# Optimization experiments

Hardware: AMD Instinct MI355X
Metric: run time of the kernel (lower is better)

Reference implementation:

```python
"""Hybrid streaming encoder trunk, one inference step (DEPTH layers), two request groups sharing weights.

Each layer (macaron, Hymba-style parallel head groups):
  x += 0.5 * SwiGLU_a(RMSNorm(x))
  h  = RMSNorm(x); z = h @ w_in  (one combined projection, columns = [q | k | v | u])
       head group A: sliding-window GQA (window 128 rounded to whole chunks, chunk-causal) with
                     per-head attention sinks, QK-norm and partial rotary on first quarter of head dims
       head group B: multi-scale causal pooling mixer on u (windows 2/4/8/16 per channel group),
                     (mean - u) -> per-group linear map -> per-channel scale
  x += concat(A, B) @ w_out
  x += 0.5 * SwiGLU_b(RMSNorm(x))
  x += sigmoid(RMSNorm(x) @ w_pe_gate) * (p[i] @ w_pe_up)

Inputs:
  x_prompt (BATCH, SEQ, D_MODEL), x_sample (DEC_BATCH, DEC_SEQ, D_MODEL)
  p_prompt (DEPTH, BATCH, SEQ, 256), p_sample (DEPTH, DEC_BATCH, DEC_SEQ, 256)
  cache_k, cache_v (DEPTH, DEC_BATCH, min(WINDOW, PAST_LEN), N_KV_HEADS, HEAD_DIM): post-norm/rotary keys, values
  state_pool (DEPTH, DEC_BATCH, POOL_HIST, POOL_WIDTH): last 15 pooling-mixer input rows
  per-layer weights stacked on a leading DEPTH axis.
Output tuple:
  (y_prompt (BATCH, SEQ, D_MODEL), y_sample (DEC_BATCH, DEC_SEQ, D_MODEL),
   new_k_prompt (DEPTH, BATCH, WINDOW, N_KV_HEADS, HEAD_DIM), new_v_prompt (same),
   new_pool_prompt (DEPTH, BATCH, POOL_HIST, POOL_WIDTH),
   new_k_sample (DEPTH, DEC_BATCH, WINDOW, N_KV_HEADS, HEAD_DIM), new_v_sample (same),
   new_pool_sample (DEPTH, DEC_BATCH, POOL_HIST, POOL_WIDTH))
"""
import jax, jax.numpy as jnp
from jax import lax

D_MODEL = 1024
BATCH = 32
SEQ = 2048
DEPTH = 2
DEC_BATCH = 32
DEC_SEQ = 64
PAST_LEN = 4096

CHUNK = 64
PE_DIM = 256
HEAD_DIM = 64
ATTN_WIDTH = D_MODEL // 2
N_HEADS = ATTN_WIDTH // HEAD_DIM
N_KV_HEADS = max(1, N_HEADS // 4)
GQA_GROUP = N_HEADS // N_KV_HEADS
POOL_WIDTH = D_MODEL - ATTN_WIDTH
POOL_WINDOWS = (2, 4, 8, 16)
N_POOL_GROUPS = len(POOL_WINDOWS)
POOL_GROUP = POOL_WIDTH // N_POOL_GROUPS
POOL_HIST = max(POOL_WINDOWS) - 1
MIX_WIDTH = ATTN_WIDTH + POOL_WIDTH
WINDOW = 128
WIN_CHUNKS = WINDOW // CHUNK
ROPE_DIM = HEAD_DIM // 4
ROPE_THETA = 500000.0
D_FF = ((8 * D_MODEL // 3 + 255) // 256) * 256
EPS = 1e-6
NEG = -1e30
Q_COLS = N_HEADS * HEAD_DIM
KV_COLS = N_KV_HEADS * HEAD_DIM
IN_COLS = Q_COLS + 2 * KV_COLS + POOL_WIDTH


def rmsnorm(x, g):
    xf = x.astype(jnp.float32)
    y = xf * lax.rsqrt(jnp.mean(xf * xf, axis=-1, keepdims=True) + EPS)
    return (y * g.astype(jnp.float32)).astype(x.dtype)


def swiglu(h, w_in, w_out):
    gate, up = jnp.split(h @ w_in, 2, axis=-1)
    return (jax.nn.silu(gate) * up) @ w_out


def rope_partial(x, pos):
    half = ROPE_DIM // 2
    inv = jnp.power(jnp.float32(ROPE_THETA), -jnp.arange(half, dtype=jnp.float32) / half)
    ang = pos.astype(jnp.float32)[:, None] * inv[None, :]
    cos = jnp.cos(ang)[:, None, :]
    sin = jnp.sin(ang)[:, None, :]
    xf = x.astype(jnp.float32)
    x1, x2, rest = xf[..., :half], xf[..., half:ROPE_DIM], xf[..., ROPE_DIM:]
    out = jnp.concatenate([x1 * cos - x2 * sin, x2 * cos + x1 * sin, rest], axis=-1)
    return out.astype(x.dtype)


def mixer_inputs(h, w_in, q_norm, k_norm, pos):
    B, T, _ = h.shape
    z = h @ w_in
    q, k, v, u = jnp.split(z, [Q_COLS, Q_COLS + KV_COLS, Q_COLS + 2 * KV_COLS], axis=-1)
    q = rope_partial(rmsnorm(q.reshape(B, T, N_HEADS, HEAD_DIM), q_norm), pos)
    k = rope_partial(rmsnorm(k.reshape(B, T, N_KV_HEADS, HEAD_DIM), k_norm), pos)
    v = v.reshape(B, T, N_KV_HEADS, HEAD_DIM)
    return q, k, v, u


def attend(q, k, v, valid, sinks):
    B, N, Lq = q.shape[:3]
    qg = q.reshape(B, N, Lq, N_KV_HEADS, GQA_GROUP, HEAD_DIM)
    s = jnp.einsum('bnqhgd,bnshd->bnhgqs', qg, k).astype(jnp.float32) * (HEAD_DIM ** -0.5)
    s = jnp.where(valid[None, :, None, None, None, :], s, NEG)
    sink = jnp.broadcast_to(sinks.astype(jnp.float32).reshape(1, 1, N_KV_HEADS, GQA_GROUP, 1, 1),
                            s.shape[:-1] + (1,))
    pr = jax.nn.softmax(jnp.concatenate([s, sink], axis=-1), axis=-1)[..., :-1]
    o = jnp.einsum('bnhgqs,bnshd->bnqhgd', pr.astype(v.dtype), v)
    return o.reshape(B, N, Lq, ATTN_WIDTH)


def window_attn_prompt(q, k, v, sinks):
    B, T = q.shape[:2]
    NC = T // CHUNK
    pad = WIN_CHUNKS * CHUNK

    def band(x):
        xp = jnp.pad(x, ((0, 0), (pad, 0), (0, 0), (0, 0)))
        xc = xp.reshape(B, NC + WIN_CHUNKS, CHUNK, N_KV_HEADS, HEAD_DIM)
        return jnp.concatenate([xc[:, j:j + NC] for j in range(WIN_CHUNKS + 1)], axis=2)

    kb, vb = band(k), band(v)
    key_pos = (jnp.arange(NC)[:, None] * CHUNK - pad
               + jnp.arange((WIN_CHUNKS + 1) * CHUNK)[None, :])
    o = attend(q.reshape(B, NC, CHUNK, N_HEADS, HEAD_DIM), kb, vb, key_pos >= 0, sinks)
    return o.reshape(B, T, ATTN_WIDTH)


def window_attn_cached(q, k_all, v_all, sinks):
    B, T = q.shape[:2]
    Lk = k_all.shape[1]
    o = attend(q[:, None], k_all[:, None], v_all[:, None], jnp.ones((1, Lk), dtype=bool), sinks)
    return o.reshape(B, T, ATTN_WIDTH)


def pool_mix(u_ext, pos, w_pool, pool_scale):
    B = u_ext.shape[0]
    T = pos.shape[0]
    uf = u_ext.astype(jnp.float32)
    cs = jnp.concatenate([jnp.zeros_like(uf[:, :1]), lax.cumsum(uf, axis=1)], axis=1)
    end = cs[:, POOL_HIST + 1:]
    means = []
    for gi, w in enumerate(POOL_WINDOWS):
        sl = slice(gi * POOL_GROUP, (gi + 1) * POOL_GROUP)
        start = cs[:, POOL_HIST + 1 - w:POOL_HIST + 1 - w + T, sl]
        cnt = jnp.minimum(pos + 1, w).astype(jnp.float32)[:, None]
        means.append((end[..., sl] - start) / cnt)
    d = (jnp.concatenate(means, axis=-1) - uf[:, POOL_HIST:]).astype(u_ext.dtype)
    d = d.reshape(B, T, N_POOL_GROUPS, POOL_GROUP)
    y = jnp.einsum('btgc,gcd->btgd', d, w_pool).reshape(B, T, POOL_WIDTH)
    return y * pool_scale


def run_layer(x, pe, pos, k_hist, v_hist, u_hist, wts, i):
    x = x + 0.5 * swiglu(rmsnorm(x, wts['norm_ffa'][i]), wts['w_ffa_in'][i], wts['w_ffa_out'][i])
    h = rmsnorm(x, wts['norm_mix'][i])
    q, k, v, u = mixer_inputs(h, wts['w_in'][i], wts['q_norm'][i], wts['k_norm'][i], pos)
    if k_hist is None:
        a = window_attn_prompt(q, k, v, wts['sinks'][i])
        k_all, v_all = k, v
        u_ext = jnp.pad(u, ((0, 0), (POOL_HIST, 0), (0, 0)))
    else:
        k_all = jnp.concatenate([k_hist, k], axis=1)
        v_all = jnp.concatenate([v_hist, v], axis=1)
        a = window_attn_cached(q, k_all, v_all, wts['sinks'][i])
        u_ext = jnp.concatenate([u_hist, u], axis=1)
    m = pool_mix(u_ext, pos, wts['w_pool'][i], wts['pool_scale'][i])
    x = x + jnp.concatenate([a, m], axis=-1) @ wts['w_out'][i]
    x = x + 0.5 * swiglu(rmsnorm(x, wts['norm_ffb'][i]), wts['w_ffb_in'][i], wts['w_ffb_out'][i])
    gate = jax.nn.sigmoid(rmsnorm(x, wts['norm_pe'][i]) @ wts['w_pe_gate'][i])
    x = x + gate * (pe @ wts['w_pe_up'][i])
    return x, k_all[:, -WINDOW:], v_all[:, -WINDOW:], u_ext[:, -POOL_HIST:]


def setup_inputs(seed: int = 0) -> dict:
    key = jax.random.key(seed)
    ks = iter(jax.random.split(key, 32))

    def nrm(shape, scale):
        return jax.random.normal(next(ks), shape, jnp.float32) * scale

    win_rows = min(WINDOW, PAST_LEN)
    return {
        "x_prompt": nrm((BATCH, SEQ, D_MODEL), 1.0),
        "x_sample": nrm((DEC_BATCH, DEC_SEQ, D_MODEL), 1.0),
        "p_prompt": nrm((DEPTH, BATCH, SEQ, PE_DIM), 1.0),
        "p_sample": nrm((DEPTH, DEC_BATCH, DEC_SEQ, PE_DIM), 1.0),
        "cache_k": nrm((DEPTH, DEC_BATCH, win_rows, N_KV_HEADS, HEAD_DIM), 1.0),
        "cache_v": nrm((DEPTH, DEC_BATCH, win_rows, N_KV_HEADS, HEAD_DIM), 1.0),
        "state_pool": nrm((DEPTH, DEC_BATCH, POOL_HIST, POOL_WIDTH), 1.0),
        "norm_ffa": 1.0 + nrm((DEPTH, D_MODEL), 0.05),
        "w_ffa_in": nrm((DEPTH, D_MODEL, 2 * D_FF), D_MODEL ** -0.5),
        "w_ffa_out": nrm((DEPTH, D_FF, D_MODEL), D_FF ** -0.5),
        "norm_mix": 1.0 + nrm((DEPTH, D_MODEL), 0.05),
        "w_in": nrm((DEPTH, D_MODEL, IN_COLS), D_MODEL ** -0.5),
        "q_norm": 1.0 + nrm((DEPTH, HEAD_DIM), 0.05),
        "k_norm": 1.0 + nrm((DEPTH, HEAD_DIM), 0.05),
        "sinks": nrm((DEPTH, N_HEADS), 1.0),
        "w_pool": nrm((DEPTH, N_POOL_GROUPS, POOL_GROUP, POOL_GROUP), POOL_GROUP ** -0.5),
        "pool_scale": 1.0 + nrm((DEPTH, POOL_WIDTH), 0.05),
        "w_out": nrm((DEPTH, MIX_WIDTH, D_MODEL), MIX_WIDTH ** -0.5),
        "norm_ffb": 1.0 + nrm((DEPTH, D_MODEL), 0.05),
        "w_ffb_in": nrm((DEPTH, D_MODEL, 2 * D_FF), D_MODEL ** -0.5),
        "w_ffb_out": nrm((DEPTH, D_FF, D_MODEL), D_FF ** -0.5),
        "norm_pe": 1.0 + nrm((DEPTH, D_MODEL), 0.05),
        "w_pe_gate": nrm((DEPTH, D_MODEL, D_MODEL), D_MODEL ** -0.5),
        "w_pe_up": nrm((DEPTH, PE_DIM, D_MODEL), PE_DIM ** -0.5),
    }


def reference(x_prompt, x_sample, p_prompt, p_sample, cache_k, cache_v, state_pool,
              norm_ffa, w_ffa_in, w_ffa_out, norm_mix, w_in, q_norm, k_norm, sinks,
              w_pool, pool_scale, w_out, norm_ffb, w_ffb_in, w_ffb_out,
              norm_pe, w_pe_gate, w_pe_up):
    wts = dict(norm_ffa=norm_ffa, w_ffa_in=w_ffa_in, w_ffa_out=w_ffa_out,
               norm_mix=norm_mix, w_in=w_in, q_norm=q_norm, k_norm=k_norm, sinks=sinks,
               w_pool=w_pool, pool_scale=pool_scale, w_out=w_out,
               norm_ffb=norm_ffb, w_ffb_in=w_ffb_in, w_ffb_out=w_ffb_out,
               norm_pe=norm_pe, w_pe_gate=w_pe_gate, w_pe_up=w_pe_up)
    pos_p = jnp.arange(x_prompt.shape[1], dtype=jnp.int32)
    pos_s = PAST_LEN + jnp.arange(x_sample.shape[1], dtype=jnp.int32)
    xp, xs = x_prompt, x_sample
    kp, vp, up, ksm, vsm, usm = [], [], [], [], [], []
    for i in range(DEPTH):
        xp, k1, v1, u1 = run_layer(xp, p_prompt[i], pos_p, None, None, None, wts, i)
        xs, k2, v2, u2 = run_layer(xs, p_sample[i], pos_s, cache_k[i], cache_v[i], state_pool[i], wts, i)
        kp.append(k1); vp.append(v1); up.append(u1)
        ksm.append(k2); vsm.append(v2); usm.append(u2)
    return (xp, xs, jnp.stack(kp), jnp.stack(vp), jnp.stack(up),
            jnp.stack(ksm), jnp.stack(vsm), jnp.stack(usm))
```

## Files before the change

kernel.hip:

```cpp
#include <hip/hip_runtime.h>
#include <hip/hip_cooperative_groups.h>
#include <cstdio>
#include <cstdint>
namespace cg = cooperative_groups;
namespace pg8 {
#define PG8_LAS __attribute__((address_space(3)))
typedef unsigned short bf16_t;
typedef short bf16x8 __attribute__((ext_vector_type(8)));
typedef float f32x4 __attribute__((ext_vector_type(4)));
typedef unsigned u32x4 __attribute__((ext_vector_type(4)));
constexpr int BM = 256, BK = 64, HALF = 128, HTB = HALF * BK * 2  , STAGE_BYTES = 8 * HTB, NXCD = 8, WGM = 8;

__host__ __device__ __forceinline__ int lds_byte(int r, int c) { const int st = (r >> 4) * 2 + (c >> 5), rr = r & 15, cc = c & 31, ob = rr * 64 + cc * 2; return st * 1024 + (ob ^ (((ob >> 9) & 1) << 5)); }
__host__ __device__ __forceinline__ void stage_rc(int b, int& R, int& C) { const int st = b / 1024, sb = b % 1024, swz = sb ^ (((sb >> 9) & 1) << 5); R = (st >> 1) * 16 + swz / 64; C = (st & 1) * 32 + (swz % 64) / 2; }
__host__ __device__ __forceinline__ int perm32(int rho) { const int n = rho >> 4, i = rho & 15; return 8 * (i >> 2) + 4 * n + (i & 3); }

struct Unit { int pm, pn; };
struct Gemm { const bf16_t* A; const bf16_t* Bt; int M, N, K; };

struct StaticOrder {
    int nM, nN, nwg, G, c;
    __host__ __device__ void init(int M, int N, int G_, int c_) { nM = M / BM; nN = N / BM; nwg = nM * nN; G = G_; c = c_; }
    __host__ __device__ bool next(int i, Unit& u) const {
        const long L = (long)i * G + c; if (L >= nwg) return false;
        int wgid = (int)L; { const int q = nwg / NXCD, r = nwg % NXCD, xcd = wgid % NXCD, off = wgid / NXCD; wgid = (xcd < r ? xcd * (q + 1) : r * (q + 1) + (xcd - r) * q) + off; }
        const int nig = WGM * nN, gid = wgid / nig, fm = gid * WGM, gsz = (nM - fm) < WGM ? (nM - fm) : WGM;
        u.pm = fm + ((wgid % nig) % gsz); u.pn = (wgid % nig) / gsz; return true;
    }
    __device__ __forceinline__ void a_ready(const Unit&) const {}
    __device__ __forceinline__ void done(const Unit&) const {}
};
__device__ __forceinline__ unsigned cvt_pk_bf16(float lo, float hi) { unsigned r; asm volatile("v_cvt_pk_bf16_f32 %0, %1, %2" : "=v"(r) : "v"(lo), "v"(hi)); return r; }
typedef float f32x2 __attribute__((ext_vector_type(2)));
template <class Epi, class Sched, bool ALIGN_EPI = false, bool SP2 = false>
__device__ __forceinline__ void gemm_phase(PG8_LAS unsigned char* lds, const Gemm g, const Sched& S, const Epi& E) {
    int tid_ = threadIdx.x; asm volatile("" : "+v"(tid_));
    const int tid = tid_, wid = __builtin_amdgcn_readfirstlane(tid >> 6), lane = tid & 63, wr = wid >> 2, wc = wid & 3, fr = lane & 15, fq = lane >> 4;
    const int K = g.K, nt = K / BK;
    unsigned voffA[2], voffB[2];
#pragma unroll
    for (int i = 0; i < 2; ++i) { int R, C; stage_rc(tid * 16 + i * 8192, R, C); const int Rb = Epi::PERM ? ((R & ~31) + perm32(R & 31)) : R;
        voffA[i] = (unsigned)(R * K + C) * 2u; voffB[i] = (unsigned)(Rb * K + C) * 2u; }
    const size_t kstep = (size_t)(BK * 2);
    const size_t hstep = (size_t)HALF * K * 2;
    const size_t tstep = 2 * hstep;
    const unsigned ldsw = (unsigned)wid * 1024u;
    const int aoff = lds_byte(wr * 64 + fr, fq * 8), boff = lds_byte(wc * 32 + fr, fq * 8);
#define PG8_SA(b, h) (((b) * 2 + (h)) * HTB)
#define PG8_SB(b, h) ((4 + (b) * 2 + (h)) * HTB)
#define PG8_STAGE(bufoff, gbase, voff) do { _Pragma("unroll") for (int _i = 0; _i < 2; ++_i) \
        __builtin_amdgcn_global_load_lds((const unsigned*)((const char*)(gbase) + (voff)[_i]), (PG8_LAS unsigned*)(lds + (bufoff) + ldsw + _i * 8192), 16, 0, 0); } while (0)
#define PG8_LDA(dst, b, h) do { _Pragma("unroll") for (int m = 0; m < 4; ++m) _Pragma("unroll") for (int k = 0; k < 2; ++k) dst[m][k] = *(const PG8_LAS bf16x8*)(lds + PG8_SA(b, h) + aoff + m * 2048 + k * 1024); } while (0)
#define PG8_LDB(dst, b, h) do { _Pragma("unroll") for (int n = 0; n < 2; ++n) _Pragma("unroll") for (int k = 0; k < 2; ++k) dst[n][k] = *(const PG8_LAS bf16x8*)(lds + PG8_SB(b, h) + boff + n * 2048 + k * 1024); } while (0)
#define PG8_MMA(ai, bj, At, Bt) do { __builtin_amdgcn_s_setprio(1); _Pragma("unroll") for (int m = 0; m < 4; ++m) _Pragma("unroll") for (int n = 0; n < 2; ++n) _Pragma("unroll") for (int k = 0; k < 2; ++k) \
        acc[ai][bj][m][n] = __builtin_amdgcn_mfma_f32_16x16x32_bf16(Bt[n][k], At[m][k], acc[ai][bj][m][n], 0, 0, 0); __builtin_amdgcn_s_setprio(0); } while (0)
#define PG8_WAIT_V(n) asm volatile("s_waitcnt vmcnt(" #n ")" ::: "memory")
#define PG8_WAIT_L(n) asm volatile("s_waitcnt lgkmcnt(" #n ")" ::: "memory")
#define PG8_BAR __builtin_amdgcn_s_barrier()
#define PG8_SCHED __builtin_amdgcn_sched_barrier(0)
    Unit cur, nxt; int ui = 0;
    if (!S.next(0, cur)) return;
    f32x4 acc[2][2][4][2];
#pragma unroll
    for (int a = 0; a < 2; ++a)
#pragma unroll
        for (int b = 0; b < 2; ++b)
#pragma unroll
            for (int m = 0; m < 4; ++m)
#pragma unroll
// ... 65 lines not shown
        cur = nxt; cA = nA; cB = nB; ++ui;
        if constexpr (ALIGN_EPI) { if (wr == 1) PG8_BAR; }
    }
    PG8_WAIT_V(0);
    if constexpr (!ALIGN_EPI) { if (wr == 0) PG8_BAR; }
    PG8_BAR;
    if constexpr (Epi::AFTER_DRAIN) { E.fused(acc, cur, wr, wc, fr, fq, lds, wid, lane); S.done(cur); }
#undef PG8_SA
#undef PG8_SB
#undef PG8_STAGE
#undef PG8_LDA
#undef PG8_LDB
#undef PG8_MMA
#undef PG8_WAIT_V
#undef PG8_WAIT_L
#undef PG8_BAR
#undef PG8_SCHED
}
}

#define LAS __attribute__((address_space(3)))
using pg8::f32x4; using pg8::u32x4; using pg8::bf16_t; using pg8::bf16x8; using pg8::Unit;
typedef float f32x2 __attribute__((ext_vector_type(2)));
typedef __bf16 bf16x2_t __attribute__((ext_vector_type(2)));
typedef unsigned u32x2 __attribute__((ext_vector_type(2)));
constexpr int DM = 1024, DFF = 2816, NFF2 = 5632, NIN = 1280, PED = 256;
constexpr int MP = 65536, MS = 2048, MT = MP + MS;
constexpr int NB = 32, SEQ = 2048, DSEQ = 64, NLAYER = 2;
constexpr float EPS = 1e-6f, LOG2E = 1.4426950408889634f;
constexpr size_t MiB = 1u << 20;
constexpr size_t WL_FFA_IN = 0, WL_FFA_OUT = 11 * MiB, WL_IN = WL_FFA_OUT + 5 * MiB + MiB / 2, WL_OUT = WL_IN + 2 * MiB + MiB / 2, WL_FFB_IN = WL_OUT + 2 * MiB,
                 WL_FFB_OUT = WL_FFB_IN + 11 * MiB, WL_PEG = WL_FFB_OUT + 5 * MiB + MiB / 2, WL_PEU = WL_PEG + 2 * MiB, WL_POOL = WL_PEU + MiB / 2, WL_STRIDE = 41 * MiB;
static_assert(WL_POOL + 131072 <= WL_STRIDE, "weights map");
constexpr size_t WS_W = 0, WS_XB = 82 * MiB, WS_ACT = 214 * MiB, WS_Z = WS_ACT, WS_MIX = WS_ACT + 165 * MiB, WS_U = WS_ACT, WS_PB = 577 * MiB, WS_SSQ = 643 * MiB, WS_ROPE = 646 * MiB, WS_XB2 = 647 * MiB, WS_U2 = 779 * MiB, WS_END = 911 * MiB;
static_assert((size_t)MT * DM * 2 == 132 * MiB && (size_t)MT * DFF * 2 == 363 * MiB && (size_t)MT * NIN * 2 == 165 * MiB && (size_t)2 * MT * PED * 2 == 66 * MiB, "buffer sizes");
constexpr size_t O_Y = 0, O_KP = (size_t)MT * DM, O_VP = O_KP + 1048576, O_UP = O_VP + 1048576, O_KS = O_UP + 491520, O_VS = O_KS + 1048576, O_US = O_VS + 1048576, O_END = O_US + 491520;

struct Params {
    const float* in[24]; float* out; unsigned char* ws;
};
enum { I_XP = 0, I_XS, I_PP, I_PS, I_CK, I_CV, I_SP, I_NFFA, I_WFFA_IN, I_WFFA_OUT, I_NMIX, I_WIN, I_QN, I_KN, I_SINK, I_WPOOL, I_PSCALE, I_WOUT, I_NFFB, I_WFFB_IN, I_WFFB_OUT, I_NPE, I_WPEG, I_WPEU };

__device__ __forceinline__ unsigned pk2(float lo, float hi) { f32x2 v = {lo, hi}; bf16x2_t b = __builtin_convertvector(v, bf16x2_t); return __builtin_bit_cast(unsigned, b); }
__device__ __forceinline__ float bflo(unsigned w) { return __uint_as_float(w << 16); }
__device__ __forceinline__ float bfhi(unsigned w) { return __uint_as_float(w & 0xffff0000u); }
__device__ __forceinline__ float rstd_of(const float* ssq, int row) { return __builtin_amdgcn_rsqf(ssq[row] * (1.0f / 1024.0f) + EPS); }
__device__ __forceinline__ float silu_f(float g) { return g * __builtin_amdgcn_rcpf(1.0f + __builtin_amdgcn_exp2f(-LOG2E * g)); }
__device__ __forceinline__ float sigm_f(float g) { return __builtin_amdgcn_rcpf(1.0f + __builtin_amdgcn_exp2f(-LOG2E * g)); }
__device__ __forceinline__ float wave_sum(float v) {
#pragma unroll
    for (int o = 1; o < 64; o <<= 1) v += __shfl_xor(v, o);
    return v;
}

struct EpiSwiglu {
    static constexpr bool PERM = true, AFTER_DRAIN = false;
    bf16_t* act; const float* ssq;
    __device__ __forceinline__ void operator()(const f32x4 (&acc)[2][2][4][2], const Unit& u, int wr, int wc, int fr, int fq) const {
        const int row0 = u.pm * 256 + wr * 64 + fr, col0 = u.pn * 128 + wc * 32 + 8 * fq;
#pragma unroll
        for (int ai = 0; ai < 2; ++ai)
#pragma unroll
            for (int m = 0; m < 4; ++m) {
                const int row = row0 + ai * 128 + m * 16; const float rs = rstd_of(ssq, row);
                const f32x4 g0 = acc[ai][0][m][0] * rs, g1 = acc[ai][0][m][1] * rs, u0 = acc[ai][1][m][0] * rs, u1 = acc[ai][1][m][1] * rs;
                u32x4 w;
                w.x = pk2(silu_f(g0[0]) * u0[0], silu_f(g0[1]) * u0[1]); w.y = pk2(silu_f(g0[2]) * u0[2], silu_f(g0[3]) * u0[3]);
// ... 54 lines not shown
                if (m & 1) asm volatile("" ::: "memory");
            }
    }
};

__device__ __forceinline__ void transpose_item(const float* W, int K, int N, bf16_t* WT, const float* gk, int mode, LAS float* scr, int item, int lane) {
    const int nblk = N / 32, kb = item / nblk, nb = item % nblk, k0 = 64 * kb, n0 = 32 * nb;
    const int sc = (mode == 1) ? (((n0 >> 7) & 1) * DFF + (n0 >> 8) * 128 + (n0 & 127)) : n0;
#pragma unroll 8
    for (int i = 0; i < 32; ++i) { const int kk = 2 * i + (lane >> 5); const float gv = gk ? gk[k0 + kk] : 1.0f; scr[kk * 33 + (lane & 31)] = W[(size_t)(k0 + kk) * N + sc + (lane & 31)] * gv; }
    asm volatile("s_waitcnt lgkmcnt(0)" ::: "memory");
    const int c = lane & 7;
#pragma unroll
    for (int j = 0; j < 4; ++j) { const int n = (lane >> 3) + 8 * j; const LAS float* s = scr + (8 * c) * 33 + n;
        u32x4 o; o.x = pk2(s[0 * 33], s[1 * 33]); o.y = pk2(s[2 * 33], s[3 * 33]); o.z = pk2(s[4 * 33], s[5 * 33]); o.w = pk2(s[6 * 33], s[7 * 33]);
        *(u32x4*)(WT + (size_t)(n0 + n) * K + k0 + 8 * c) = o; }
    asm volatile("s_waitcnt lgkmcnt(0)" ::: "memory");
}
__device__ __forceinline__ float rope_inv(int i) {
    return i == 0 ? 1.0f : i == 1 ? 0.1939227432012558f : i == 2 ? 0.03760603070259094f : i == 3 ? 0.007292664609849453f : i == 4 ? 0.0014142135623842478f : i == 5 ? 0.00027424818836152554f : i == 6 ? 5.3182957344688475e-05f : 1.0313385246263351e-05f;
}
__device__ __forceinline__ void sincos_d(float angf, float& c, float& s) {
    const double a = (double)angf; const double n = __builtin_rint(a * 0.63661977236758134308);
    const double r = __builtin_fma(-n, 1.5707963267948966192, a) - n * 6.123233995736766e-17; const double r2 = r * r;
    double sp = -7.6471637318198164759e-13; sp = sp * r2 + 1.6059043836821614599e-10; sp = sp * r2 - 2.5052108385441718775e-8; sp = sp * r2 + 2.7557319223985890653e-6; sp = sp * r2 - 1.9841269841269841270e-4; sp = sp * r2 + 8.3333333333333333333e-3; sp = sp * r2 - 1.6666666666666666667e-1;
    const double sn = r + r * r2 * sp;
    double cp = 4.7794773323873852974e-14; cp = cp * r2 - 1.1470745597729724714e-11; cp = cp * r2 + 2.0876756987868098979e-9; cp = cp * r2 - 2.7557319223985890653e-7; cp = cp * r2 + 2.4801587301587301587e-5; cp = cp * r2 - 1.3888888888888888889e-3; cp = cp * r2 + 4.1666666666666666667e-2; cp = cp * r2 - 0.5;
    const double cs = 1.0 + r2 * cp;
    const int q = ((int)n) & 3;
    const double cc = (q == 0) ? cs : (q == 1) ? -sn : (q == 2) ? -cs : sn;
    const double ss = (q == 0) ? sn : (q == 1) ? cs : (q == 2) ? -sn : -cs;
    c = (float)cc; s = (float)ss;
}
__device__ __forceinline__ void prologue(const Params& p, LAS unsigned char* L) {
    const int tid = threadIdx.x, lane = tid & 63, wave = __builtin_amdgcn_readfirstlane(tid >> 6);
    const int G = gridDim.x, gw = blockIdx.x * 8 + wave, NGW = G * 8; const int gt = blockIdx.x * 512 + tid, NGT = G * 512;
    LAS float* scr = (LAS float*)(L + wave * 16384);
    unsigned char* ws = p.ws;
    constexpr int I_FI = 16 * 176, I_FO = 44 * 32, I_IN = 16 * 40, I_O = 16 * 32, I_PG = 16 * 32, I_PU = 4 * 32;
    constexpr int PER_LAYER = 2 * I_FI + 2 * I_FO + I_IN + I_O + I_PG + I_PU;
    for (int it = gw; it < NLAYER * PER_LAYER; it += NGW) {
        const int l = it / PER_LAYER; int r = it % PER_LAYER; unsigned char* wl = ws + WS_W + (size_t)l * WL_STRIDE;
        if (r < I_FI) { transpose_item(p.in[I_WFFA_IN] + (size_t)l * DM * NFF2, DM, NFF2, (bf16_t*)(wl + WL_FFA_IN), p.in[I_NFFA] + l * DM, 1, scr, r, lane); continue; } r -= I_FI;
        if (r < I_FI) { transpose_item(p.in[I_WFFB_IN] + (size_t)l * DM * NFF2, DM, NFF2, (bf16_t*)(wl + WL_FFB_IN), p.in[I_NFFB] + l * DM, 1, scr, r, lane); continue; } r -= I_FI;
        if (r < I_FO) { transpose_item(p.in[I_WFFA_OUT] + (size_t)l * DFF * DM, DFF, DM, (bf16_t*)(wl + WL_FFA_OUT), nullptr, 0, scr, r, lane); continue; } r -= I_FO;
        if (r < I_FO) { transpose_item(p.in[I_WFFB_OUT] + (size_t)l * DFF * DM, DFF, DM, (bf16_t*)(wl + WL_FFB_OUT), nullptr, 0, scr, r, lane); continue; } r -= I_FO;
        if (r < I_IN) { transpose_item(p.in[I_WIN] + (size_t)l * DM * NIN, DM, NIN, (bf16_t*)(wl + WL_IN), p.in[I_NMIX] + l * DM, 0, scr, r, lane); continue; } r -= I_IN;
        if (r < I_O) { transpose_item(p.in[I_WOUT] + (size_t)l * DM * DM, DM, DM, (bf16_t*)(wl + WL_OUT), nullptr, 0, scr, r, lane); continue; } r -= I_O;
        if (r < I_PG) { transpose_item(p.in[I_WPEG] + (size_t)l * DM * DM, DM, DM, (bf16_t*)(wl + WL_PEG), p.in[I_NPE] + l * DM, 0, scr, r, lane); continue; } r -= I_PG;
        transpose_item(p.in[I_WPEU] + (size_t)l * PED * DM, PED, DM, (bf16_t*)(wl + WL_PEU), nullptr, 0, scr, r, lane);
    }
    for (int t = gt; t < NLAYER * 4 * 128 * 16; t += NGT) {
        const int ko = t & 15, n = (t >> 4) & 127, g = (t >> 11) & 3, l = t >> 13;
        const float* src = p.in[I_WPOOL] + ((size_t)(l * 4 + g) * 128 + 8 * ko) * 128 + n; const float sc = p.in[I_PSCALE][l * 512 + g * 128 + n];
        u32x4 o; o.x = pk2(src[0] * sc, src[128] * sc); o.y = pk2(src[256] * sc, src[384] * sc); o.z = pk2(src[512] * sc, src[640] * sc); o.w = pk2(src[768] * sc, src[896] * sc);
        *(u32x4*)((bf16_t*)(ws + WS_W + (size_t)l * WL_STRIDE + WL_POOL) + ((size_t)g * 128 + n) * 128 + 8 * ko) = o;
    }
    bf16_t* xb = (bf16_t*)(ws + WS_XB); float* ssq = (float*)(ws + WS_SSQ);
    for (int m = gw; m < MT; m += NGW) {
        const float* xr = (m < MP) ? p.in[I_XP] + (size_t)m * DM : p.in[I_XS] + (size_t)(m - MP) * DM;
        f32x4 v[4]; float s = 0.f;
#pragma unroll
        for (int j = 0; j < 4; ++j) { v[j] = *((const f32x4*)xr + lane + 64 * j); s += (v[j][0] * v[j][0] + v[j][1] * v[j][1]) + (v[j][2] * v[j][2] + v[j][3] * v[j][3]); }
        s = wave_sum(s);
#pragma unroll
        for (int j = 0; j < 4; ++j) { u32x2 o; o.x = pk2(v[j][0], v[j][1]); o.y = pk2(v[j][2], v[j][3]); *((u32x2*)(xb + (size_t)m * DM) + lane + 64 * j) = o; }
        if (lane == 0) ssq[m] = s;
    }
// ... 23 lines not shown
__device__ __forceinline__ void unpack8(u32x4 w, float* v) { v[0] = bflo(w.x); v[1] = bfhi(w.x); v[2] = bflo(w.y); v[3] = bfhi(w.y); v[4] = bflo(w.z); v[5] = bfhi(w.z); v[6] = bflo(w.w); v[7] = bfhi(w.w); }

template <int W> __device__ __forceinline__ void pool_stage(const Params& p, const bf16_t* z, int layer, bool is_s, int b, int c, int tok0, int g, int half, int lane, LAS unsigned char* L) {
    const int oct = lane & 15, tq = lane >> 4, c0 = 128 * g + 8 * oct, t0 = 32 * half + 8 * tq;
    const float* sp = p.in[I_SP] + ((size_t)layer * NB + b) * 15 * 512 + c0;
    u32x4 raw[W + 7];
#pragma unroll
    for (int j = 0; j < W + 7; ++j) {
        const int t = t0 - (W - 1) + j;
        u32x4 r = {0u, 0u, 0u, 0u};
        if (t >= 0 || (!is_s && c * 64 + t >= 0)) r = *(const u32x4*)(z + (size_t)(tok0 + t) * NIN + 768 + c0);
        else if (is_s) { const f32x4 a = *(const f32x4*)(sp + (15 + t) * 512), bb = *(const f32x4*)(sp + (15 + t) * 512 + 4); r.x = pk2(a[0], a[1]); r.y = pk2(a[2], a[3]); r.z = pk2(bb[0], bb[1]); r.w = pk2(bb[2], bb[3]); }
        raw[j] = r;
    }
    float sum[8];
#pragma unroll
    for (int i = 0; i < 8; ++i) sum[i] = 0.f;
#pragma unroll
    for (int j = 0; j < W - 1; ++j) { float u[8]; unpack8(raw[j], u);
#pragma unroll
        for (int i = 0; i < 8; ++i) sum[i] += u[i]; }
#pragma unroll
    for (int ti = 0; ti < 8; ++ti) {
        const int t = t0 + ti; float u[8], ul[8], d[8]; unpack8(raw[W - 1 + ti], u); unpack8(raw[ti], ul);
        const int cnt = is_s ? W : min(c * 64 + t + 1, W); const float rc = 1.0f / (float)cnt;
#pragma unroll
        for (int i = 0; i < 8; ++i) { sum[i] += u[i]; d[i] = sum[i] * rc - u[i]; sum[i] -= ul[i]; }
        *(LAS bf16x8*)(L + (t * DROW + c0) * 2) = pack8(d);
        if (t >= 49 && (is_s || c == 31)) { float* o = p.out + (is_s ? O_US : O_UP) + (((size_t)layer * NB + b) * 15 + (t - 49)) * 512 + c0;
            *(f32x4*)o = (f32x4){u[0], u[1], u[2], u[3]}; *(f32x4*)(o + 4) = (f32x4){u[4], u[5], u[6], u[7]}; }
    }
}

__device__ __forceinline__ void mixer_unit(const Params& p, int layer, int cu, LAS unsigned char* L) {
    int tid_ = threadIdx.x; asm volatile("" : "+v"(tid_));
    const int tid = tid_, lane = tid & 63, wave = __builtin_amdgcn_readfirstlane(tid >> 6);
    const bool is_s = cu >= 1024;
    const int b = is_s ? cu - 1024 : (cu >> 5), c = is_s ? 0 : (cu & 31);
    const int tok0 = is_s ? MP + b * 64 : b * SEQ + c * 64;
    const int kstart = is_s ? 0 : (c >= 2 ? 0 : (2 - c) * 64);
    const int pidx0 = is_s ? 2048 : c * 64;
    const bf16_t* z = (const bf16_t*)(p.ws + WS_Z); bf16_t* mix = (bf16_t*)(p.ws + WS_MIX);
    const float* rope = (const float*)(p.ws + WS_ROPE);
    const int q16 = lane & 15, quad = lane >> 4, h = wave, kvhq = h >> 2;
    const int piece = tid & 31, rsub = tid >> 5, sub = piece & 7, kvh = (piece >> 3) & 1; const bool isK = piece < 16;
    const int klo = is_s ? 128 : kstart, npass = (192 - klo) >> 4;
    u32x4 raw[12], qraw[4][2];
#pragma unroll
    for (int ps = 0; ps < 12; ++ps) if (ps < npass) raw[ps] = *(const u32x4*)(z + (size_t)(tok0 + klo + 16 * ps + rsub - 128) * NIN + 512 + piece * 8);
    if (is_s) {
#pragma unroll 1
        for (int ps = 0; ps < 8; ++ps) {
            const int kk = 16 * ps + rsub; const size_t o = ((((size_t)layer * NB + b) * 128 + kk) * 2 + kvh) * 64 + sub * 8;
            const float* src = (isK ? p.in[I_CK] : p.in[I_CV]) + o;
            const f32x4 a0 = *(const f32x4*)src, a1 = *(const f32x4*)(src + 4);
            float v[8] = {a0[0], a0[1], a0[2], a0[3], a1[0], a1[1], a1[2], a1[3]};
            *(LAS bf16x8*)(L + (isK ? LK_OFF : LV_OFF) + ((kvh * 192 + kk) * KROW + sub * 8) * 2) = pack8(v);
            if (kk >= 64) { float* dst = p.out + (isK ? O_KS : O_VS) + ((((size_t)layer * NB + b) * 128 + (kk - 64)) * 2 + kvh) * 64 + sub * 8; *(f32x4*)dst = a0; *(f32x4*)(dst + 4) = a1; }
        }
    }
    {
        float kn[8];
#pragma unroll
        for (int i = 0; i < 8; ++i) kn[i] = p.in[I_KN][layer * 64 + sub * 8 + i];
#pragma unroll
        for (int ps = 0; ps < 12; ++ps) if (ps < npass) {
            const int kk = klo + 16 * ps + rsub;
            float v[8]; unpack8(raw[ps], v);
// ... 115 lines not shown
        const int g = wave >> 1, half = wave & 1;
        if (g == 0) pool_stage<2>(p, z, layer, is_s, b, c, tok0, g, half, lane, L);
        else if (g == 1) pool_stage<4>(p, z, layer, is_s, b, c, tok0, g, half, lane, L);
        else if (g == 2) pool_stage<8>(p, z, layer, is_s, b, c, tok0, g, half, lane, L);
        else pool_stage<16>(p, z, layer, is_s, b, c, tok0, g, half, lane, L);
    }
    __syncthreads();
    {
        const int g = wave >> 1, th = wave & 1;
        bf16x8 dfr[2][4];
#pragma unroll
        for (int tb = 0; tb < 2; ++tb)
#pragma unroll
            for (int ks = 0; ks < 4; ++ks) dfr[tb][ks] = *(const LAS bf16x8*)(L + ((32 * th + 16 * tb + q16) * DROW + 128 * g + 32 * ks + 8 * quad) * 2);
        const bf16_t* wp = (const bf16_t*)(p.ws + WS_W + (size_t)layer * WL_STRIDE + WL_POOL) + (size_t)g * 128 * 128;
#pragma unroll 2
        for (int nt = 0; nt < 8; ++nt) {
            bf16x8 wf[4];
#pragma unroll
            for (int ks = 0; ks < 4; ++ks) wf[ks] = *(const bf16x8*)(wp + (16 * nt + q16) * 128 + 32 * ks + 8 * quad);
#pragma unroll
            for (int tb = 0; tb < 2; ++tb) {
                f32x4 o = (f32x4){0.f, 0.f, 0.f, 0.f};
#pragma unroll
                for (int ks = 0; ks < 4; ++ks) o = __builtin_amdgcn_mfma_f32_16x16x32_bf16(wf[ks], dfr[tb][ks], o, 0, 0, 0);
                u32x2 ww; ww.x = pk2(o[0], o[1]); ww.y = pk2(o[2], o[3]);
                *(u32x2*)(mix + (size_t)(tok0 + 32 * th + 16 * tb + q16) * DM + 512 + 128 * g + 16 * nt + 4 * quad) = ww;
            }
        }
    }
    __syncthreads();
}

constexpr int LDS_BYTES = 131072 + 4096;
__global__ void __launch_bounds__(512, 2) hymba_fwd(Params p) {
    extern __shared__ __attribute__((aligned(16))) unsigned char lds_raw[];
    LAS unsigned char* L = (LAS unsigned char*)lds_raw;
    cg::grid_group grid = cg::this_grid();
#define PHASE_VARS size_t oz_ = 0; int ly = layer; asm volatile("" : "+s"(oz_), "+s"(ly)); unsigned char* ws = p.ws + oz_; bf16_t* xb = (bf16_t*)(ws + WS_XB); bf16_t* act = (bf16_t*)(ws + WS_ACT); bf16_t* zb = (bf16_t*)(ws + WS_Z); bf16_t* mixb = (bf16_t*)(ws + WS_MIX); bf16_t* ub = (bf16_t*)(ws + WS_U); \
        float* xres = p.out + O_Y; unsigned char* wl = ws + WS_W + (size_t)ly * WL_STRIDE; float* sq = (float*)(ws + WS_SSQ) + (size_t)ly * 4 * MT; (void)xb; (void)act; (void)zb; (void)mixb; (void)ub; (void)xres; (void)wl; (void)sq;
    const int G = gridDim.x, c = blockIdx.x;
    prologue(p, L);
    grid.sync();
#pragma unroll 1
    for (int layer = 0; layer < NLAYER; ++layer) {
        { PHASE_VARS pg8::Gemm g{ly == 0 ? xb : (const bf16_t*)(ws + WS_XB2), (const bf16_t*)(wl + WL_FFA_IN), MT, NFF2, DM}; pg8::StaticOrder S; S.init(MT, NFF2, G, c); EpiSwiglu E{act, sq};
          pg8::gemm_phase<EpiSwiglu, pg8::StaticOrder, true, true>(L, g, S, E); }
        grid.sync();
        { PHASE_VARS pg8::Gemm g{act, (const bf16_t*)(wl + WL_FFA_OUT), MT, DM, DFF}; pg8::StaticOrder S; S.init(MT, DM, G, c);
          EpiResid<0> E{ly == 0 ? xb : (const bf16_t*)(ws + WS_XB2), xb, nullptr, sq + MT, 0.5f, nullptr, nullptr};
          pg8::gemm_phase<EpiResid<0>, pg8::StaticOrder, true, true>(L, g, S, E); }
        grid.sync();
        { PHASE_VARS pg8::Gemm g{xb, (const bf16_t*)(wl + WL_IN), MT, NIN, DM}; pg8::StaticOrder S; S.init(MT, NIN, G, c); EpiStore E{zb, NIN, sq + MT};
          pg8::gemm_phase<EpiStore, pg8::StaticOrder, true, true>(L, g, S, E); }
        grid.sync();
#pragma unroll 1
        for (int cu = c; cu < 1056; cu += G) { const int un = (G == 256 && cu < 1024) ? ((cu & 255) << 2) + (cu >> 8) : cu; mixer_unit(p, layer, un, L); }
        grid.sync();
        { PHASE_VARS pg8::Gemm g{mixb, (const bf16_t*)(wl + WL_OUT), MT, DM, DM}; pg8::StaticOrder S; S.init(MT, DM, G, c);
          EpiResid<0> E{xb, xb, nullptr, sq + 2 * MT, 1.0f, nullptr, nullptr};
          pg8::gemm_phase<EpiResid<0>, pg8::StaticOrder, true, true>(L, g, S, E); }
        grid.sync();
        { PHASE_VARS pg8::Gemm g{xb, (const bf16_t*)(wl + WL_FFB_IN), MT, NFF2, DM}; pg8::StaticOrder S; S.init(MT, NFF2, G, c); EpiSwiglu E{act, sq + 2 * MT};
          pg8::gemm_phase<EpiSwiglu, pg8::StaticOrder, true, true>(L, g, S, E); }
        grid.sync();
        { PHASE_VARS pg8::Gemm g{act, (const bf16_t*)(wl + WL_FFB_OUT), MT, DM, DFF}; pg8::StaticOrder S; S.init(MT, DM, G, c);
          EpiResid<0> E{xb, xb, nullptr, sq + 3 * MT, 0.5f, nullptr, nullptr};
          pg8::gemm_phase<EpiResid<0>, pg8::StaticOrder, true, true>(L, g, S, E); }
        if (G == 256 ? c >= 32 : true) { PHASE_VARS pg8::Gemm g{(const bf16_t*)(ws + WS_PB) + (size_t)ly * MT * PED, (const bf16_t*)(wl + WL_PEU), MT, DM, PED}; pg8::StaticOrder S;
          if (G == 256) S.init(MT, DM, 224, c - 32); else S.init(MT, DM, G, c);
          EpiStore E{(bf16_t*)(ws + WS_U2), DM, nullptr};
          pg8::gemm_phase<EpiStore, pg8::StaticOrder, true, true>(L, g, S, E); }
        grid.sync();
        { PHASE_VARS pg8::Gemm g{xb, (const bf16_t*)(wl + WL_PEG), MT, DM, DM}; pg8::StaticOrder S; S.init(MT, DM, G, c);
          EpiResid<1> E{xb, (bf16_t*)(ws + WS_XB2), ly + 1 < NLAYER ? nullptr : xres, sq + 4 * MT, 1.0f, (const bf16_t*)(ws + WS_U2), sq + 3 * MT};
          pg8::gemm_phase<EpiResid<1>, pg8::StaticOrder, true, true>(L, g, S, E); }
        if (layer + 1 < NLAYER) grid.sync();
    }
}

extern "C" void kernel_launch(void* const* d_in, const int* in_sizes, int n_in, void* d_out, int out_size, void* d_ws, size_t ws_size, hipStream_t stream) {
    static int grid = 0;
    if (grid == 0) {
        if (n_in != 24 || in_sizes[0] != MP * DM || (size_t)out_size != O_END || ws_size < WS_END) { fprintf(stderr, "kernel_launch: unexpected shapes (n_in %d, in0 %d, out %d, ws %zu)\n", n_in, n_in > 0 ? in_sizes[0] : -1, out_size, ws_size); grid = -1; return; }
        int dev = 0, cus = 0, per_cu = 0;
        if (hipGetDevice(&dev) != hipSuccess || hipDeviceGetAttribute(&cus, hipDeviceAttributeMultiprocessorCount, dev) != hipSuccess) { grid = -1; return; }
        if (hipFuncSetAttribute((const void*)hymba_fwd, hipFuncAttributeMaxDynamicSharedMemorySize, LDS_BYTES) != hipSuccess) { fprintf(stderr, "kernel_launch: hipFuncSetAttribute failed\n"); grid = -1; return; }
        if (hipOccupancyMaxActiveBlocksPerMultiprocessor(&per_cu, (const void*)hymba_fwd, 512, LDS_BYTES) != hipSuccess || per_cu < 1) { fprintf(stderr, "kernel_launch: occupancy query says %d\n", per_cu); per_cu = 1; }
        (void)hipGetLastError();
        grid = cus * 1;
    }
    if (grid < 0) return;
    Params p{};
    for (int i = 0; i < 24; ++i) p.in[i] = (const float*)d_in[i];
    p.out = (float*)d_out; p.ws = (unsigned char*)d_ws;
    void* args[] = {&p};
    hipError_t e = hipLaunchCooperativeKernel((const void*)hymba_fwd, dim3(grid), dim3(512), args, LDS_BYTES, stream);
    if (e != hipSuccess) fprintf(stderr, "kernel_launch: cooperative launch failed: %s (grid %d)\n", hipGetErrorString(e), grid);
}
```

Before: 6.599 ms.

## Replace cooperative grid.sync with hierarchical per-XCD atomic barrier

Swaps the cooperative-groups grid.sync between GEMM and mixer phases for a custom two-level barrier. Workgroups first arrive on a counter for their own XCD, then one leader per XCD arrives on a top-level counter, with spin-waits and a timeout escape. The barrier words are zeroed by a memset before each launch. It also computes thread ids via mbcnt with a wave-uniform wave index and narrows some scheduler arithmetic to int, aiming to cut barrier latency and scalar overhead. The risks are correctness under the timeout path and the added memset launch.

```diff
diff --git a/kernel.hip b/kernel.hip
--- a/kernel.hip
+++ b/kernel.hip
@@ -3,6 +3,7 @@
 #include <cstdio>
 #include <cstdint>
 namespace cg = cooperative_groups;
+__device__ __forceinline__ int tid_of(int wv) { return wv * 64 + (int)__builtin_amdgcn_mbcnt_hi(~0u, __builtin_amdgcn_mbcnt_lo(~0u, 0u)); }
 namespace pg8 {
 #define PG8_LAS __attribute__((address_space(3)))
 typedef unsigned short bf16_t;
@@ -22,8 +23,8 @@
     int nM, nN, nwg, G, c;
     __host__ __device__ void init(int M, int N, int G_, int c_) { nM = M / BM; nN = N / BM; nwg = nM * nN; G = G_; c = c_; }
     __host__ __device__ bool next(int i, Unit& u) const {
-        const long L = (long)i * G + c; if (L >= nwg) return false;
-        int wgid = (int)L; { const int q = nwg / NXCD, r = nwg % NXCD, xcd = wgid % NXCD, off = wgid / NXCD; wgid = (xcd < r ? xcd * (q + 1) : r * (q + 1) + (xcd - r) * q) + off; }
+        const int L = i * G + c; if (L >= nwg) return false;
+        int wgid = L; { const int q = nwg / NXCD, r = nwg % NXCD, xcd = wgid % NXCD, off = wgid / NXCD; wgid = (xcd < r ? xcd * (q + 1) : r * (q + 1) + (xcd - r) * q) + off; }
         const int nig = WGM * nN, gid = wgid / nig, fm = gid * WGM, gsz = (nM - fm) < WGM ? (nM - fm) : WGM;
         u.pm = fm + ((wgid % nig) % gsz); u.pn = (wgid % nig) / gsz; return true;
     }
@@ -33,8 +34,8 @@
 __device__ __forceinline__ unsigned cvt_pk_bf16(float lo, float hi) { unsigned r; asm volatile("v_cvt_pk_bf16_f32 %0, %1, %2" : "=v"(r) : "v"(lo), "v"(hi)); return r; }
 typedef float f32x2 __attribute__((ext_vector_type(2)));
 template <class Epi, class Sched, bool ALIGN_EPI = false, bool SP2 = false>
-__device__ __forceinline__ void gemm_phase(PG8_LAS unsigned char* lds, const Gemm g, const Sched& S, const Epi& E) {
-    int tid_ = threadIdx.x; asm volatile("" : "+v"(tid_));
+__device__ __forceinline__ void gemm_phase(PG8_LAS unsigned char* lds, const Gemm g, const Sched& S, const Epi& E, int wv) {
+    int tid_ = tid_of(wv); asm volatile("" : "+v"(tid_));
     const int tid = tid_, wid = __builtin_amdgcn_readfirstlane(tid >> 6), lane = tid & 63, wr = wid >> 2, wc = wid & 3, fr = lane & 15, fq = lane >> 4;
     const int K = g.K, nt = K / BK;
     unsigned voffA[2], voffB[2];
@@ -166,7 +167,7 @@
 constexpr size_t WL_FFA_IN = 0, WL_FFA_OUT = 11 * MiB, WL_IN = WL_FFA_OUT + 5 * MiB + MiB / 2, WL_OUT = WL_IN + 2 * MiB + MiB / 2, WL_FFB_IN = WL_OUT + 2 * MiB,
                  WL_FFB_OUT = WL_FFB_IN + 11 * MiB, WL_PEG = WL_FFB_OUT + 5 * MiB + MiB / 2, WL_PEU = WL_PEG + 2 * MiB, WL_POOL = WL_PEU + MiB / 2, WL_STRIDE = 41 * MiB;
 static_assert(WL_POOL + 131072 <= WL_STRIDE, "weights map");
-constexpr size_t WS_W = 0, WS_XB = 82 * MiB, WS_ACT = 214 * MiB, WS_Z = WS_ACT, WS_MIX = WS_ACT + 165 * MiB, WS_U = WS_ACT, WS_PB = 577 * MiB, WS_SSQ = 643 * MiB, WS_ROPE = 646 * MiB, WS_XB2 = 647 * MiB, WS_U2 = 779 * MiB, WS_END = 911 * MiB;
+constexpr size_t WS_W = 0, WS_XB = 82 * MiB, WS_ACT = 214 * MiB, WS_Z = WS_ACT, WS_MIX = WS_ACT + 165 * MiB, WS_U = WS_ACT, WS_PB = 577 * MiB, WS_SSQ = 643 * MiB, WS_ROPE = 646 * MiB, WS_BAR = 646 * MiB + 512 * 1024, WS_XB2 = 647 * MiB, WS_U2 = 779 * MiB, WS_END = 911 * MiB;
 static_assert((size_t)MT * DM * 2 == 132 * MiB && (size_t)MT * DFF * 2 == 363 * MiB && (size_t)MT * NIN * 2 == 165 * MiB && (size_t)2 * MT * PED * 2 == 66 * MiB, "buffer sizes");
 constexpr size_t O_Y = 0, O_KP = (size_t)MT * DM, O_VP = O_KP + 1048576, O_UP = O_VP + 1048576, O_KS = O_UP + 491520, O_VS = O_KS + 1048576, O_US = O_VS + 1048576, O_END = O_US + 491520;
 
@@ -287,8 +288,8 @@
     const double ss = (q == 0) ? sn : (q == 1) ? cs : (q == 2) ? -sn : -cs;
     c = (float)cc; s = (float)ss;
 }
-__device__ __forceinline__ void prologue(const Params& p, LAS unsigned char* L) {
-    const int tid = threadIdx.x, lane = tid & 63, wave = __builtin_amdgcn_readfirstlane(tid >> 6);
+__device__ __forceinline__ void prologue(const Params& p, LAS unsigned char* L, int wv) {
+    const int tid = tid_of(wv), lane = tid & 63, wave = __builtin_amdgcn_readfirstlane(tid >> 6);
     const int G = gridDim.x, gw = blockIdx.x * 8 + wave, NGW = G * 8; const int gt = blockIdx.x * 512 + tid, NGT = G * 512;
     LAS float* scr = (LAS float*)(L + wave * 16384);
     unsigned char* ws = p.ws;
@@ -378,8 +379,8 @@
     }
 }
 
-__device__ __forceinline__ void mixer_unit(const Params& p, int layer, int cu, LAS unsigned char* L) {
-    int tid_ = threadIdx.x; asm volatile("" : "+v"(tid_));
+__device__ __forceinline__ void mixer_unit(const Params& p, int layer, int cu, LAS unsigned char* L, int wv) {
+    int tid_ = tid_of(wv); asm volatile("" : "+v"(tid_));
     const int tid = tid_, lane = tid & 63, wave = __builtin_amdgcn_readfirstlane(tid >> 6);
     const bool is_s = cu >= 1024;
     const int b = is_s ? cu - 1024 : (cu >> 5), c = is_s ? 0 : (cu & 31);
@@ -561,50 +562,125 @@
     __syncthreads();
 }
 
+#define XB_TMO      128
+#define XB_XCNT(j)  (256  + 64 * (j))
+#define XB_XSUB(j)  (1280 + 64 * (j))
+#define XB_XGEN(j)  (2304 + 64 * (j))
+#define XB_TOP      3328
+#define XB_TOPGEN   3392
+#define XCD_BAR_WORDS 3456
+#define XB_SPIN_CAP (1u << 18)
+
+__device__ __forceinline__ unsigned xb_ld(unsigned* p)              { return __hip_atomic_load(p, __ATOMIC_RELAXED, __HIP_MEMORY_SCOPE_AGENT); }
+__device__ __forceinline__ unsigned xb_add(unsigned* p, unsigned v) { return __hip_atomic_fetch_add(p, v, __ATOMIC_RELAXED, __HIP_MEMORY_SCOPE_AGENT); }
+__device__ __forceinline__ unsigned xb_xcc_id() { return (unsigned)__builtin_amdgcn_s_getreg((3 << 11) | 20) & 0xFu; }
+#define XB_SPIN(cond, bar) do { unsigned _sp = 0; while (cond) { __builtin_amdgcn_s_sleep(1); \
+    if ((++_sp & 255u) == 0u) { if (xb_ld(&(bar)[XB_TMO])) break; if (_sp > XB_SPIN_CAP) { atomicAdd(&(bar)[XB_TMO], 1u); break; } } } } while (0)
+
+struct XcdBarrier {
+    unsigned* bar; unsigned x;
+    volatile LAS unsigned* st;
+};
+
+__device__ __forceinline__ XcdBarrier xcd_barrier_post(unsigned* bar, volatile LAS unsigned* st) {
+    XcdBarrier b; b.bar = bar; b.x = xb_xcc_id(); b.st = st;
+    if (threadIdx.x == 0) (void)xb_add(&bar[XB_XCNT(b.x)], 1u);
+    return b;
+}
+__device__ __forceinline__ void xcd_barrier_complete(unsigned* bar, unsigned x, unsigned& nloc, unsigned& nx) {
+    const unsigned G = gridDim.x * gridDim.y * gridDim.z;
+    unsigned sum, cnt, mine, sp = 0u;
+    for (;;) {
+        sum = 0u; cnt = 0u; mine = 0u;
+#pragma unroll
+        for (unsigned j = 0; j < 16; ++j) { const unsigned c = xb_ld(&bar[XB_XCNT(j)]); sum += c; cnt += (c > 0u) ? 1u : 0u; mine = (j == x) ? c : mine; }
+        if (sum == G) break;
+        __builtin_amdgcn_s_sleep(1);
+        if ((++sp & 255u) == 0u) { if (xb_ld(&bar[XB_TMO])) break; if (sp > XB_SPIN_CAP) { atomicAdd(&bar[XB_TMO], 1u); break; } }
+    }
+    nloc = mine > 0u ? mine : 1u; nx = cnt > 0u ? cnt : 1u;
+}
+
+__device__ __forceinline__ void xcd_barrier(const XcdBarrier& b, bool t0) {
+    asm volatile("s_waitcnt vmcnt(0)" ::: "memory");
+    __syncthreads();
+    if (t0) {
+        unsigned* bar = b.bar;
+        __builtin_amdgcn_s_waitcnt(0);
+        unsigned nloc = b.st[0], nx = b.st[1];
+        if (nloc == 0u) { xcd_barrier_complete(bar, b.x, nloc, nx); b.st[0] = nloc; b.st[1] = nx; }
+        const unsigned old = xb_add(&bar[XB_XSUB(b.x)], 1u);
+        const unsigned gen = old / nloc;
+        if (old + 1u == (gen + 1u) * nloc) {
+            __builtin_amdgcn_fence(__ATOMIC_RELEASE, "agent");
+            asm volatile("s_waitcnt vmcnt(0)" ::: "memory");
+            const unsigned og = xb_add(&bar[XB_TOP], 1u);
+            const unsigned tg = og / nx;
+            if (og + 1u == (tg + 1u) * nx) xb_add(&bar[XB_TOPGEN], 1u);
+            else XB_SPIN(xb_ld(&bar[XB_TOPGEN]) == tg, bar);
+            __builtin_amdgcn_fence(__ATOMIC_ACQUIRE, "agent");
+            xb_add(&bar[XB_XGEN(b.x)], 1u);
+            asm volatile("s_waitcnt vmcnt(0)" ::: "memory");
+        } else {
+            XB_SPIN(xb_ld(&bar[XB_XGEN(b.x)]) == gen, bar);
+            __builtin_amdgcn_fence(__ATOMIC_ACQUIRE, "agent");
+            asm volatile("s_waitcnt vmcnt(0)" ::: "memory");
+        }
+    }
+    __syncthreads();
+}
+
 constexpr int LDS_BYTES = 131072 + 4096;
 __global__ void __launch_bounds__(512, 2) hymba_fwd(Params p) {
     extern __shared__ __attribute__((aligned(16))) unsigned char lds_raw[];
     LAS unsigned char* L = (LAS unsigned char*)lds_raw;
     cg::grid_group grid = cg::this_grid();
+    const int wv = __builtin_amdgcn_readfirstlane((int)threadIdx.x >> 6);
 #define PHASE_VARS size_t oz_ = 0; int ly = layer; asm volatile("" : "+s"(oz_), "+s"(ly)); unsigned char* ws = p.ws + oz_; bf16_t* xb = (bf16_t*)(ws + WS_XB); bf16_t* act = (bf16_t*)(ws + WS_ACT); bf16_t* zb = (bf16_t*)(ws + WS_Z); bf16_t* mixb = (bf16_t*)(ws + WS_MIX); bf16_t* ub = (bf16_t*)(ws + WS_U); \
         float* xres = p.out + O_Y; unsigned char* wl = ws + WS_W + (size_t)ly * WL_STRIDE; float* sq = (float*)(ws + WS_SSQ) + (size_t)ly * 4 * MT; (void)xb; (void)act; (void)zb; (void)mixb; (void)ub; (void)xres; (void)wl; (void)sq;
     const int G = gridDim.x, c = blockIdx.x;
-    prologue(p, L);
+#define XBAR() do { XcdBarrier bar_; bar_.bar = (unsigned*)(p.ws + WS_BAR); bar_.x = xb_xcc_id(); bar_.st = (volatile LAS unsigned*)(L + 131072 + 64); int t_ = tid_of(wv); asm volatile("" : "+v"(t_)); xcd_barrier(bar_, t_ == 0); } while (0)
+    volatile LAS unsigned* bst = (volatile LAS unsigned*)(L + 131072 + 64);
+    if (threadIdx.x == 0) { bst[0] = 0u; bst[1] = 0u; }
+    __syncthreads();
+    (void)xcd_barrier_post((unsigned*)(p.ws + WS_BAR), bst);
+    prologue(p, L, wv);
     grid.sync();
 #pragma unroll 1
     for (int layer = 0; layer < NLAYER; ++layer) {
         { PHASE_VARS pg8::Gemm g{ly == 0 ? xb : (const bf16_t*)(ws + WS_XB2), (const bf16_t*)(wl + WL_FFA_IN), MT, NFF2, DM}; pg8::StaticOrder S; S.init(MT, NFF2, G, c); EpiSwiglu E{act, sq};
-          pg8::gemm_phase<EpiSwiglu, pg8::StaticOrder, true, true>(L, g, S, E); }
-        grid.sync();
+          pg8::gemm_phase<EpiSwiglu, pg8::StaticOrder, true, true>(L, g, S, E, wv); }
+        XBAR();
         { PHASE_VARS pg8::Gemm g{act, (const bf16_t*)(wl + WL_FFA_OUT), MT, DM, DFF}; pg8::StaticOrder S; S.init(MT, DM, G, c);
           EpiResid<0> E{ly == 0 ? xb : (const bf16_t*)(ws + WS_XB2), xb, nullptr, sq + MT, 0.5f, nullptr, nullptr};
-          pg8::gemm_phase<EpiResid<0>, pg8::StaticOrder, true, true>(L, g, S, E); }
-        grid.sync();
+          pg8::gemm_phase<EpiResid<0>, pg8::StaticOrder, true, true>(L, g, S, E, wv); }
+        XBAR();
         { PHASE_VARS pg8::Gemm g{xb, (const bf16_t*)(wl + WL_IN), MT, NIN, DM}; pg8::StaticOrder S; S.init(MT, NIN, G, c); EpiStore E{zb, NIN, sq + MT};
-          pg8::gemm_phase<EpiStore, pg8::StaticOrder, true, true>(L, g, S, E); }
-        grid.sync();
+          pg8::gemm_phase<EpiStore, pg8::StaticOrder, true, true>(L, g, S, E, wv); }
+        XBAR();
 #pragma unroll 1
-        for (int cu = c; cu < 1056; cu += G) { const int un = (G == 256 && cu < 1024) ? ((cu & 255) << 2) + (cu >> 8) : cu; mixer_unit(p, layer, un, L); }
-        grid.sync();
+        for (int cu = c; cu < 1056; cu += G) { int Gl = G; asm volatile("" : "+s"(Gl)); const int un = (Gl == 256 && cu < 1024) ? ((cu & 255) << 2) + (cu >> 8) : cu; mixer_unit(p, layer, un, L, wv); }
+        XBAR();
         { PHASE_VARS pg8::Gemm g{mixb, (const bf16_t*)(wl + WL_OUT), MT, DM, DM}; pg8::StaticOrder S; S.init(MT, DM, G, c);
           EpiResid<0> E{xb, xb, nullptr, sq + 2 * MT, 1.0f, nullptr, nullptr};
-          pg8::gemm_phase<EpiResid<0>, pg8::StaticOrder, true, true>(L, g, S, E); }
-        grid.sync();
+          pg8::gemm_phase<EpiResid<0>, pg8::StaticOrder, true, true>(L, g, S, E, wv); }
+        XBAR();
         { PHASE_VARS pg8::Gemm g{xb, (const bf16_t*)(wl + WL_FFB_IN), MT, NFF2, DM}; pg8::StaticOrder S; S.init(MT, NFF2, G, c); EpiSwiglu E{act, sq + 2 * MT};
-          pg8::gemm_phase<EpiSwiglu, pg8::StaticOrder, true, true>(L, g, S, E); }
-        grid.sync();
+          pg8::gemm_phase<EpiSwiglu, pg8::StaticOrder, true, true>(L, g, S, E, wv); }
+        XBAR();
         { PHASE_VARS pg8::Gemm g{act, (const bf16_t*)(wl + WL_FFB_OUT), MT, DM, DFF}; pg8::StaticOrder S; S.init(MT, DM, G, c);
           EpiResid<0> E{xb, xb, nullptr, sq + 3 * MT, 0.5f, nullptr, nullptr};
-          pg8::gemm_phase<EpiResid<0>, pg8::StaticOrder, true, true>(L, g, S, E); }
-        if (G == 256 ? c >= 32 : true) { PHASE_VARS pg8::Gemm g{(const bf16_t*)(ws + WS_PB) + (size_t)ly * MT * PED, (const bf16_t*)(wl + WL_PEU), MT, DM, PED}; pg8::StaticOrder S;
-          if (G == 256) S.init(MT, DM, 224, c - 32); else S.init(MT, DM, G, c);
+          pg8::gemm_phase<EpiResid<0>, pg8::StaticOrder, true, true>(L, g, S, E, wv); }
+        int Gf = G, cf = c; asm volatile("" : "+s"(Gf), "+s"(cf));
+        if (Gf == 256 ? cf >= 32 : true) { PHASE_VARS pg8::Gemm g{(const bf16_t*)(ws + WS_PB) + (size_t)ly * MT * PED, (const bf16_t*)(wl + WL_PEU), MT, DM, PED}; pg8::StaticOrder S;
+          if (Gf == 256) S.init(MT, DM, 224, cf - 32); else S.init(MT, DM, Gf, cf);
           EpiStore E{(bf16_t*)(ws + WS_U2), DM, nullptr};
-          pg8::gemm_phase<EpiStore, pg8::StaticOrder, true, true>(L, g, S, E); }
-        grid.sync();
+          pg8::gemm_phase<EpiStore, pg8::StaticOrder, true, true>(L, g, S, E, wv); }
+        XBAR();
         { PHASE_VARS pg8::Gemm g{xb, (const bf16_t*)(wl + WL_PEG), MT, DM, DM}; pg8::StaticOrder S; S.init(MT, DM, G, c);
           EpiResid<1> E{xb, (bf16_t*)(ws + WS_XB2), ly + 1 < NLAYER ? nullptr : xres, sq + 4 * MT, 1.0f, (const bf16_t*)(ws + WS_U2), sq + 3 * MT};
-          pg8::gemm_phase<EpiResid<1>, pg8::StaticOrder, true, true>(L, g, S, E); }
-        if (layer + 1 < NLAYER) grid.sync();
+          pg8::gemm_phase<EpiResid<1>, pg8::StaticOrder, true, true>(L, g, S, E, wv); }
+        if (layer + 1 < NLAYER) XBAR();
     }
 }
 
@@ -620,6 +696,7 @@
         grid = cus * 1;
     }
     if (grid < 0) return;
+    if (hipMemsetAsync((char*)d_ws + WS_BAR, 0, 16384, stream) != hipSuccess) { fprintf(stderr, "kernel_launch: memset of the barrier words failed\n"); return; }
     Params p{};
     for (int i = 0; i < 24; ++i) p.in[i] = (const float*)d_in[i];
     p.out = (float*)d_out; p.ws = (unsigned char*)d_ws;
```

Measured after the change: 6.422 ms. -2.7%, faster.
